# Kernel tuning notes

Hardware: AMD Instinct MI355X
Metric: run time of the kernel (lower is better)

Reference implementation:

```python
import math
import jax, jax.numpy as jnp
from jax import lax

D_MODEL = 1024
BATCH = 8
SEQ = 2048
DEPTH = 4
DEC_BATCH = 128
DEC_SEQ = 1

N_META = 16
N_MIXERS = 2
N_SSD_LAYERS = (DEPTH + 1) // 2
N_LRU_LAYERS = DEPTH // 2
CONV_WIDTH = 4
EPS = 1e-6
SSD_EXPAND = 2
D_INNER = SSD_EXPAND * D_MODEL
SSD_HEAD_DIM = 64
SSD_HEADS = D_INNER // SSD_HEAD_DIM
SSD_GROUPS = 8
SSD_HPG = SSD_HEADS // SSD_GROUPS
SSD_STATE = 128
SSD_CHUNK = 128
SSD_CONV_DIM = D_INNER + 2 * SSD_GROUPS * SSD_STATE
SSD_IN_DIM = D_INNER + SSD_CONV_DIM + SSD_HEADS
D_RNN = D_MODEL
LRU_BLOCKS = 8
LRU_BLOCK_W = D_RNN // LRU_BLOCKS
LRU_C = 8.0
D_FF = 4 * D_MODEL


def rms_norm(x, g):
    xf = x.astype(jnp.float32)
    y = xf * lax.rsqrt(jnp.mean(xf * xf, axis=-1, keepdims=True) + EPS)
    return (y * g.astype(jnp.float32)).astype(x.dtype)


def causal_conv(x, prev, w, b):
    L = x.shape[1]
    xp = jnp.concatenate([prev.astype(x.dtype), x], axis=1)
    out = b + sum(xp[:, k:k + L] * w[k] for k in range(CONV_WIDTH))
    return out, xp[:, -(CONV_WIDTH - 1):]


def segsum_exp(cs):
    Q = cs.shape[-1]
    diff = cs[..., :, None] - cs[..., None, :]
    mask = jnp.tril(jnp.ones((Q, Q), dtype=bool))
    return jnp.where(mask, jnp.exp(jnp.where(mask, diff, 0.0)), 0.0)


def ssd_chunked(xdt, a, Bm, Cm, h0, chunk):
    b, l = xdt.shape[:2]
    nc = l // chunk
    f32 = jnp.float32
    x = xdt.astype(f32).reshape(b, nc, chunk, SSD_GROUPS, SSD_HPG, SSD_HEAD_DIM)
    Bc = Bm.astype(f32).reshape(b, nc, chunk, SSD_GROUPS, SSD_STATE)
    Cc = Cm.astype(f32).reshape(b, nc, chunk, SSD_GROUPS, SSD_STATE)
    ac = a.astype(f32).reshape(b, nc, chunk, SSD_GROUPS, SSD_HPG)
    cs = jnp.cumsum(ac, axis=2)
    Lmat = segsum_exp(jnp.moveaxis(cs, 2, -1))
    cb = jnp.einsum("bclgn,bcsgn->bcgls", Cc, Bc)
    scores = cb[:, :, :, None] * Lmat
    y_diag = jnp.einsum("bcgrls,bcsgrp->bclgrp", scores, x)
    decay_to_end = jnp.exp(cs[:, :, -1:] - cs)
    chunk_states = jnp.einsum("bcsgn,bcsgrp->bcgrpn", Bc, x * decay_to_end[..., None])
    chunk_decay = jnp.exp(cs[:, :, -1])

    def step(h, inp):
        dec, st = inp
        return h * dec[..., None, None] + st, h

    h_init = h0.astype(f32).reshape(b, SSD_GROUPS, SSD_HPG, SSD_HEAD_DIM, SSD_STATE)
    h_final, h_prev = lax.scan(step, h_init, (jnp.moveaxis(chunk_decay, 1, 0), jnp.moveaxis(chunk_states, 1, 0)))
    h_prev = jnp.moveaxis(h_prev, 0, 1)
    y_off = jnp.einsum("bclgn,bcgrpn->bclgrp", Cc, h_prev) * jnp.exp(cs)[..., None]
    y = (y_diag + y_off).reshape(b, l, SSD_HEADS, SSD_HEAD_DIM)
    return y, h_final.reshape(b, SSD_HEADS, SSD_HEAD_DIM, SSD_STATE).astype(h0.dtype)


def ssd_mixer(u, conv_prev, h0, w_in, conv_w, conv_b, dt_bias, a_log, d_skip, norm_g, w_out, n_lead, chunk):
    b, l, _ = u.shape
    proj = u @ w_in
    z = proj[..., :D_INNER]
    xbc = proj[..., D_INNER:D_INNER + SSD_CONV_DIM]
    dt = proj[..., D_INNER + SSD_CONV_DIM:]
    xbc, conv_new = causal_conv(xbc, conv_prev, conv_w, conv_b)
    xbc = jax.nn.silu(xbc)
    xs = xbc[..., :D_INNER].reshape(b, l, SSD_HEADS, SSD_HEAD_DIM)
    Bm = xbc[..., D_INNER:D_INNER + SSD_GROUPS * SSD_STATE].reshape(b, l, SSD_GROUPS, SSD_STATE)
    Cm = xbc[..., D_INNER + SSD_GROUPS * SSD_STATE:].reshape(b, l, SSD_GROUPS, SSD_STATE)
    dt = jax.nn.softplus(dt.astype(jnp.float32) + dt_bias.astype(jnp.float32))
    a = dt * (-jnp.exp(a_log.astype(jnp.float32)))
    xdt = xs.astype(jnp.float32) * dt[..., None]
    if n_lead > 0:
        y1, h = ssd_chunked(xdt[:, :n_lead], a[:, :n_lead], Bm[:, :n_lead], Cm[:, :n_lead], h0, n_lead)
        y2, h = ssd_chunked(xdt[:, n_lead:], a[:, n_lead:], Bm[:, n_lead:], Cm[:, n_lead:], h, chunk)
        y = jnp.concatenate([y1, y2], axis=1)
    else:
        y, h = ssd_chunked(xdt, a, Bm, Cm, h0, chunk)
    y = y + xs.astype(jnp.float32) * d_skip.astype(jnp.float32)[:, None]
    y = y.reshape(b, l, D_INNER) * jax.nn.silu(z.astype(jnp.float32))
    yg = y.reshape(b, l, SSD_GROUPS, D_INNER // SSD_GROUPS)
    yg = yg * lax.rsqrt(jnp.mean(yg * yg, axis=-1, keepdims=True) + EPS)
    y = yg.reshape(b, l, D_INNER) * norm_g.astype(jnp.float32)
    return y.astype(u.dtype) @ w_out, conv_new, h


def rglru_mixer(u, conv_prev, h0, w_in, b_in, conv_w, conv_b, w_a, b_a, w_x, b_x, lam, w_out, b_out):
    b, l, _ = u.shape
    proj = u @ w_in + b_in
    gate = jax.nn.gelu(proj[..., :D_RNN], approximate=True)
    xr, conv_new = causal_conv(proj[..., D_RNN:], conv_prev, conv_w, conv_b)
    xb = xr.reshape(b, l, LRU_BLOCKS, LRU_BLOCK_W)
    r = jax.nn.sigmoid((jnp.einsum("blkc,kcd->blkd", xb, w_a).reshape(b, l, D_RNN) + b_a).astype(jnp.float32))
    i = jax.nn.sigmoid((jnp.einsum("blkc,kcd->blkd", xb, w_x).reshape(b, l, D_RNN) + b_x).astype(jnp.float32))
    log_a = -LRU_C * r * jax.nn.softplus(-lam.astype(jnp.float32))
    a = jnp.exp(log_a)
    mult = jnp.sqrt(-jnp.expm1(2.0 * log_a))
    bterm = mult * i * xr.astype(jnp.float32)
    bterm = bterm.at[:, 0].add(a[:, 0] * h0.astype(jnp.float32))

    def combine(c1, c2):
        a1, b1 = c1
        a2, b2 = c2
        return a1 * a2, a2 * b1 + b2

    _, h = lax.associative_scan(combine, (a, bterm), axis=1)
    y = (h * gate.astype(jnp.float32)).astype(u.dtype)
    return y @ w_out + b_out, conv_new, h[:, -1].astype(h0.dtype)


def sq_relu_mlp(x, w1, w2):
    h = jax.nn.relu(x @ w1)
    return (h * h) @ w2


def trunk(x, ssd_conv, ssd_h, lru_conv, lru_h, n_lead, chunk, p):
    n_ssd_conv, n_ssd_h, n_lru_conv, n_lru_h = [], [], [], []
    for i in range(DEPTH):
        h = rms_norm(x, p["norm_mix_pre"][i])
        j = i // N_MIXERS
        if i % N_MIXERS == 0:
            m, c_new, s_new = ssd_mixer(h, ssd_conv[j], ssd_h[j], p["ssd_w_in"][j], p["ssd_conv_w"][j],
                                        p["ssd_conv_b"][j], p["ssd_dt_bias"][j], p["ssd_a_log"][j],
                                        p["ssd_d"][j], p["ssd_norm"][j], p["ssd_w_out"][j], n_lead, chunk)
            n_ssd_conv.append(c_new)
            n_ssd_h.append(s_new)
        else:
            m, c_new, s_new = rglru_mixer(h, lru_conv[j], lru_h[j], p["lru_w_in"][j], p["lru_b_in"][j],
                                          p["lru_conv_w"][j], p["lru_conv_b"][j], p["lru_w_a"][j],
                                          p["lru_b_a"][j], p["lru_w_x"][j], p["lru_b_x"][j],
                                          p["lru_lambda"][j], p["lru_w_out"][j], p["lru_b_out"][j])
            n_lru_conv.append(c_new)
            n_lru_h.append(s_new)
        x = x + rms_norm(m, p["norm_mix_post"][i])
        h = rms_norm(x, p["norm_ffn_pre"][i])
        x = x + rms_norm(sq_relu_mlp(h, p["ffn_w1"][i], p["ffn_w2"][i]), p["norm_ffn_post"][i])
    return x, jnp.stack(n_ssd_conv), jnp.stack(n_ssd_h), jnp.stack(n_lru_conv), jnp.stack(n_lru_h)


def setup_inputs(seed: int = 0) -> dict:
    key = jax.random.key(seed)
    ks = jax.random.split(key, 40)
    nrm = jax.random.normal
    NA, NB = N_SSD_LAYERS, N_LRU_LAYERS
    dt0 = jnp.exp(jax.random.uniform(ks[10], (NA, SSD_HEADS), minval=math.log(1e-3), maxval=math.log(1e-1)))
    a_pow = jax.random.uniform(ks[20], (NB, D_RNN), minval=0.9, maxval=0.999)
    s = a_pow ** (1.0 / LRU_C)
    return {
        "x_prompt": nrm(ks[0], (BATCH, SEQ, D_MODEL), jnp.float32),
        "x_sample": nrm(ks[1], (DEC_BATCH, DEC_SEQ, D_MODEL), jnp.float32),
        "state_ssd_conv": nrm(ks[2], (NA, DEC_BATCH, CONV_WIDTH - 1, SSD_CONV_DIM), jnp.float32),
        "state_ssd_h": 0.1 * nrm(ks[3], (NA, DEC_BATCH, SSD_HEADS, SSD_HEAD_DIM, SSD_STATE), jnp.float32),
        "state_lru_conv": nrm(ks[4], (NB, DEC_BATCH, CONV_WIDTH - 1, D_RNN), jnp.float32),
        "state_lru_h": 0.5 * nrm(ks[5], (NB, DEC_BATCH, D_RNN), jnp.float32),
        "meta_tokens": nrm(ks[6], (N_META, D_MODEL), jnp.float32),
        "norm_mix_pre": 1.0 + 0.05 * nrm(ks[30], (DEPTH, D_MODEL), jnp.float32),
        "norm_mix_post": 1.0 + 0.05 * nrm(ks[31], (DEPTH, D_MODEL), jnp.float32),
        "norm_ffn_pre": 1.0 + 0.05 * nrm(ks[32], (DEPTH, D_MODEL), jnp.float32),
        "norm_ffn_post": 1.0 + 0.05 * nrm(ks[33], (DEPTH, D_MODEL), jnp.float32),
        "ssd_w_in": nrm(ks[7], (NA, D_MODEL, SSD_IN_DIM), jnp.float32) * D_MODEL ** -0.5,
        "ssd_conv_w": nrm(ks[8], (NA, CONV_WIDTH, SSD_CONV_DIM), jnp.float32) * CONV_WIDTH ** -0.5,
        "ssd_conv_b": 0.02 * nrm(ks[9], (NA, SSD_CONV_DIM), jnp.float32),
        "ssd_dt_bias": dt0 + jnp.log(-jnp.expm1(-dt0)),
        "ssd_a_log": jnp.log(jax.random.uniform(ks[11], (NA, SSD_HEADS), minval=1.0, maxval=16.0)),
        "ssd_d": 1.0 + 0.1 * nrm(ks[12], (NA, SSD_HEADS), jnp.float32),
        "ssd_norm": 1.0 + 0.05 * nrm(ks[13], (NA, D_INNER), jnp.float32),
        "ssd_w_out": nrm(ks[14], (NA, D_INNER, D_MODEL), jnp.float32) * D_INNER ** -0.5,
        "lru_w_in": nrm(ks[15], (NB, D_MODEL, 2 * D_RNN), jnp.float32) * D_MODEL ** -0.5,
        "lru_b_in": 0.02 * nrm(ks[16], (NB, 2 * D_RNN), jnp.float32),
        "lru_conv_w": nrm(ks[17], (NB, CONV_WIDTH, D_RNN), jnp.float32) * CONV_WIDTH ** -0.5,
        "lru_conv_b": 0.02 * nrm(ks[18], (NB, D_RNN), jnp.float32),
        "lru_w_a": nrm(ks[19], (NB, LRU_BLOCKS, LRU_BLOCK_W, LRU_BLOCK_W), jnp.float32) * LRU_BLOCK_W ** -0.5,
        "lru_b_a": 0.02 * nrm(ks[21], (NB, D_RNN), jnp.float32),
        "lru_w_x": nrm(ks[22], (NB, LRU_BLOCKS, LRU_BLOCK_W, LRU_BLOCK_W), jnp.float32) * LRU_BLOCK_W ** -0.5,
        "lru_b_x": 0.02 * nrm(ks[23], (NB, D_RNN), jnp.float32),
        "lru_lambda": jnp.log(s / (1.0 - s)),
        "lru_w_out": nrm(ks[24], (NB, D_RNN, D_MODEL), jnp.float32) * D_RNN ** -0.5,
# ... rest of the reference not shown
```

## Files before the change

### kernel.hip

```cpp
#include <hip/hip_runtime.h>
#include <hip/hip_cooperative_groups.h>
#include <cstdio>
#include <cstdint>
namespace cg = cooperative_groups;

constexpr int DM = 1024, NB = 8, SEQ = 2048, NMETA = 16, LP = SEQ + NMETA  , NS = 128;
constexpr int TP = NB * LP  , T = TP + NS  ;
constexpr int DI = 2048, HD = 64, NH = 32, NG = 8, NST = 128, CONVD = 4096, INDIM = 6176, DFF = 4096, DR = 1024;
constexpr int ZXW = 6144;
constexpr int NPAD_SSD = 6400;
constexpr int NSEQ = NB + NS;
constexpr float EPS = 1e-6f;

constexpr size_t O_YP = 0, O_YS = O_YP + (size_t)NB * SEQ * DM, O_PSC = O_YS + (size_t)NS * DM, O_PSH = O_PSC + (size_t)2 * NB * 3 * CONVD,
                 O_PLC = O_PSH + (size_t)2 * NB * NH * HD * NST, O_PLH = O_PLC + (size_t)2 * NB * 3 * DR, O_SSC = O_PLH + (size_t)2 * NB * DR,
                 O_SSH = O_SSC + (size_t)2 * NS * 3 * CONVD, O_SLC = O_SSH + (size_t)2 * NS * NH * HD * NST, O_SLH = O_SLC + (size_t)2 * NS * 3 * DR,
                 O_END = O_SLH + (size_t)2 * NS * DR;

enum { I_XP = 0, I_XS, I_SSC, I_SSH, I_SLC, I_SLH, I_META, I_NMPRE, I_NMPOST, I_NFPRE, I_NFPOST, I_SWIN, I_SCW, I_SCB, I_SDTB, I_SALOG, I_SD, I_SNORM, I_SWOUT,
       I_LWIN, I_LBIN, I_LCW, I_LCB, I_LWA, I_LBA, I_LWX, I_LBX, I_LLAM, I_LWOUT, I_LBOUT, I_W1, I_W2, N_IN };

#ifndef SUBREP
#define SUBREP 0
#endif
// ... 420 lines not shown
#pragma unroll
            for (int j = 0; j < 4; ++j) ((GAS v2u*)(XB + (size_t)r * DM))[lane + 64 * j] = (v2u){pk2(x[j].x * rsx, x[j].y * rsx), pk2(x[j].z * rsx, x[j].w * rsx)};
        } else {
            float* dst = nullptr;
            if (r < TP) { const int b = r / LP, t = r % LP; if (t >= NMETA) dst = a.out + O_YP + ((size_t)b * SEQ + (t - NMETA)) * DM; }
            else dst = a.out + O_YS + (size_t)(r - TP) * DM;
            if (dst) {
#pragma unroll
                for (int j = 0; j < 4; ++j) ((GAS v4f*)dst)[lane + 64 * j] = x[j]; }
        }
    }
}


#ifndef SUBREP
#define SUBREP 0
#endif
typedef short bf16x8 __attribute__((ext_vector_type(8)));
typedef short bf16x4 __attribute__((ext_vector_type(4)));
constexpr int NCH = 17, N_CITEMS = NB * NCH * NG;
constexpr int YSP = 264;
constexpr int XS = 136;
constexpr size_t SC_CST = 0;
constexpr size_t SC_HPREV = SC_CST + (size_t)NB * NCH * NH * HD * NST * 2;
constexpr size_t SC_DEC = SC_HPREV + (size_t)NB * NCH * NH * HD * NST * 2;
constexpr size_t SC_END = SC_DEC + 65536;
static_assert(SC_END <= 400 * MiB, "ssd scratch");

struct SsdItem { int b, c, g, Q, row0; };
__device__ __forceinline__ SsdItem ssd_item(int item) { SsdItem it; it.g = item % NG;
    if (item < NB * 16 * NG) { it.c = 1 + (item / NG) % 16; it.b = item / (NG * 16); } else { it.c = 0; it.b = (item - NB * 16 * NG) / NG; }
    it.Q = it.c == 0 ? NMETA : 128; it.row0 = it.b * LP + (it.c == 0 ? 0 : NMETA + 128 * (it.c - 1)); return it; }

struct DtRaw { float r0, r1; };
__device__ __forceinline__ DtRaw ssd_dt_load(const float* DT, int row0, int Q, int h, int lane) { DtRaw d; d.r0 = 0.f; d.r1 = 0.f;
    if (lane < Q) d.r0 = DT[(size_t)(row0 + lane) * 32 + h];
    if (lane + 64 < Q) d.r1 = DT[(size_t)(row0 + lane + 64) * 32 + h];
    return d; }
__device__ __forceinline__ float ssd_dt_finish(const DtRaw dr, int Q, float dtb, float Aneg, LAS float* dtl, LAS float* csl, int lane) {
    float d0 = 0.f, d1 = 0.f;
    if (lane < Q) d0 = softplus_f(dr.r0 + dtb);
    if (lane + 64 < Q) d1 = softplus_f(dr.r1 + dtb);
    float a0 = d0 * Aneg, a1 = d1 * Aneg;
#pragma unroll
    for (int o = 1; o < 64; o <<= 1) { const float t0 = __shfl_up(a0, o), t1 = __shfl_up(a1, o); if (lane >= o) { a0 += t0; a1 += t1; } }
    const float tot0 = __shfl(a0, 63); a1 += tot0;
    const float tot = __shfl(a1, 63);
    dtl[lane] = d0; dtl[lane + 64] = d1; csl[lane] = a0; csl[lane + 64] = a1;
    return tot;
}
__device__ __forceinline__ float ssd_dt_cs(const float* DT, int row0, int Q, int h, float dtb, float Aneg, LAS float* dtl, LAS float* csl, int lane) {
    return ssd_dt_finish(ssd_dt_load(DT, row0, Q, h, lane), Q, dtb, Aneg, dtl, csl, lane); }


__device__ __forceinline__ float bf_elem(const v4u& w, int k) { const unsigned x = k < 2 ? w.x : k < 4 ? w.y : k < 6 ? w.z : w.w; return (k & 1) ? bfhi(x) : bflo(x); }
struct NoMid { __device__ __forceinline__ void operator()() const {} };
template <bool ROWMAJOR, class Mid>
__device__ __forceinline__ void ssd_conv_lane(const bf16* src  , bool hasprev, const float* cw, const float* cb, int cc, LAS bf16* dst, float* cso  , int Q, const Mid& mid) {
    v4u raw[19];
#pragma unroll
    for (int i = 0; i < 3; ++i) { const v4u t = *(const GAS v4u*)(src + (ptrdiff_t)(hasprev ? i - 3 : 0) * ZXW); raw[i] = hasprev ? t : (v4u){0u, 0u, 0u, 0u}; }
#pragma unroll
    for (int i = 0; i < 16; ++i) raw[3 + i] = *(const GAS v4u*)(src + (size_t)i * ZXW);
    v4f wv[4][2], bv[2];
#pragma unroll
    for (int t = 0; t < 4; ++t) { wv[t][0] = *(const GAS v4f*)(cw + (size_t)t * CONVD + cc); wv[t][1] = *(const GAS v4f*)(cw + (size_t)t * CONVD + cc + 4); }
    bv[0] = *(const GAS v4f*)(cb + cc); bv[1] = *(const GAS v4f*)(cb + cc + 4);
    mid();
    if (cso) {
#pragma unroll
        for (int i = 0; i < 3; ++i) { float* o = cso + (size_t)i * CONVD + cc; const v4u w = raw[16 + i];
            *(GAS v4f*)o = (v4f){bflo(w.x), bfhi(w.x), bflo(w.y), bfhi(w.y)}; *(GAS v4f*)(o + 4) = (v4f){bflo(w.z), bfhi(w.z), bflo(w.w), bfhi(w.w)}; } }
#pragma unroll
    for (int kp = 0; kp < 4; ++kp) { const int k = 2 * kp;
        const v2f w0 = (v2f){wv[0][k >> 2][k & 3], wv[0][k >> 2][(k & 3) + 1]}, w1 = (v2f){wv[1][k >> 2][k & 3], wv[1][k >> 2][(k & 3) + 1]},
                  w2 = (v2f){wv[2][k >> 2][k & 3], wv[2][k >> 2][(k & 3) + 1]}, w3 = (v2f){wv[3][k >> 2][k & 3], wv[3][k >> 2][(k & 3) + 1]}, bb = (v2f){bv[k >> 2][k & 3], bv[k >> 2][(k & 3) + 1]};
#define RAW2(i) ((v2f){bf_elem(raw[i], k), bf_elem(raw[i], k + 1)})
        v2f x0 = RAW2(0), x1 = RAW2(1), x2 = RAW2(2);
        unsigned pa[4], pb[4]; v2f pv = (v2f){0.f, 0.f}; LAS bf16* d0 = dst + k * XS; LAS bf16* d1 = d0 + XS;
#pragma unroll
        for (int i = 0; i < 16; ++i) { const v2f x3 = RAW2(3 + i);
            const v2f t = bb + w0 * x0 + w1 * x1 + w2 * x2 + w3 * x3;
            v2f e; e.x = __expf(-t.x); e.y = __expf(-t.y); e = e + 1.0f;
            v2f rr; rr.x = __builtin_amdgcn_rcpf(e.x); rr.y = __builtin_amdgcn_rcpf(e.y);
            const v2f v = t * rr;
            if (!ROWMAJOR) { if (i & 1) { pa[(i >> 1) & 3] = pg8::cvt_pk_bf16(pv.x, v.x); pb[(i >> 1) & 3] = pg8::cvt_pk_bf16(pv.y, v.y);
                    if ((i & 7) == 7) { *(LAS v4u*)(d0 + (i - 7)) = (v4u){pa[0], pa[1], pa[2], pa[3]}; *(LAS v4u*)(d1 + (i - 7)) = (v4u){pb[0], pb[1], pb[2], pb[3]}; } } else pv = v; }
            else *(LAS unsigned*)(dst + i * XS + k) = pg8::cvt_pk_bf16(v.x, v.y);
            x0 = x1; x1 = x2; x2 = x3; }
#undef RAW2
        if (!ROWMAJOR && Q < 32) { *(LAS v4u*)(d0 + 16) = (v4u){0u, 0u, 0u, 0u}; *(LAS v4u*)(d0 + 24) = (v4u){0u, 0u, 0u, 0u}; *(LAS v4u*)(d1 + 16) = (v4u){0u, 0u, 0u, 0u}; *(LAS v4u*)(d1 + 24) = (v4u){0u, 0u, 0u, 0u}; }
        __builtin_amdgcn_sched_barrier(0); }
}
template <bool SA, class Mid>
__device__ __forceinline__ void ssd_conv_tile(const bf16* ZX, int row0, int g, int Q, bool hasprev, const float* cw, const float* cb, LAS bf16* XT, LAS bf16* Bd, LAS bf16* Cs,
                                              float* cso_base, int lane, int wave, const Mid& mid) {
    const int cg = lane & 31, rh = lane >> 5, wq = wave & 3, s0 = 32 * wq + 16 * rh; const bool isx = wave < 4;
    const bool active = s0 < Q && !(!isx && SA && cg >= 16);
    const int cc = isx ? 256 * g + 8 * cg : (cg < 16 ? DI + 128 * g + 8 * cg : DI + NG * NST + 128 * g + 8 * (cg - 16));
    const bf16* src = ZX + (size_t)(row0 + s0) * ZXW + DI + cc;
    float* cso = (cso_base && s0 + 16 == Q) ? cso_base : nullptr;
    if (isx) { if (active) ssd_conv_lane<false>(src, hasprev || s0 > 0, cw, cb, cc, XT + (8 * cg) * XS + s0, cso, Q, mid); }
    else if (SA) { if (active) ssd_conv_lane<false>(src, hasprev || s0 > 0, cw, cb, cc, Bd + (8 * cg) * XS + s0, cso, Q, NoMid()); }
    else { if (active) ssd_conv_lane<true>(src, hasprev || s0 > 0, cw, cb, cc, (cg < 16 ? Bd + 8 * cg : Cs + 8 * (cg - 16)) + s0 * XS, cso, Q, NoMid()); }
}

__device__ __forceinline__ void ssd_phase_a(unsigned char* ws, float* out, LAS unsigned char* lds, int j, int tid, int lane, int wave) {
    const bf16* ZX = (const bf16*)(ws + WS_ZX); const float* DT = (const float*)(ws + WS_DT); bf16* YN = (bf16*)(ws + WS_YN);
    bf16* CST = (bf16*)(ws + WS_SCR + SC_CST); float* DEC = (float*)(ws + WS_SCR + SC_DEC);
    const float* cw = arg_in(I_SCW) + (size_t)j * 4 * CONVD; const float* cb = arg_in(I_SCB) + (size_t)j * CONVD;
    const float* dtbias = arg_in(I_SDTB) + j * NH; const float* alog = arg_in(I_SALOG) + j * NH; const float* dsk = arg_in(I_SD) + j * NH;
    LAS bf16* XWT = (LAS bf16*)lds;
    LAS bf16* BT = XWT + 256 * XS;
    LAS float* DTL = (LAS float*)(BT + 128 * XS);
    LAS float* CSL = DTL + 512;
    LAS float* WL = CSL + 512;
    const int tid0 = tid;
    const int n_all = N_CITEMS + NS * NG, n_ext = (SUBREP & 4) ? n_all + NS * NG : (SUBREP & 32) ? n_all + 1024 : n_all;
    for (int item_ = blockIdx.x; item_ < n_ext; item_ += gridDim.x) {
        const int item = item_ < n_all ? item_ : (SUBREP & 32) ? item_ - n_all : item_ - NS * NG;
        int tid = tid0; asm volatile("" : "+v"(tid));
        const int lane = tid & 63, fr = lane & 15, fq = lane >> 4;
        __syncthreads();
        if (item < N_CITEMS) {
            const SsdItem it = ssd_item(item); const int Q = it.Q;
            ssd_conv_tile<true>(ZX, it.row0, it.g, Q, it.c > 0, cw, cb, XWT, BT, nullptr, nullptr, lane, wave, NoMid());
            if (SUBREP & 1) { asm volatile("" ::: "memory"); ssd_conv_tile<true>(ZX, it.row0, it.g, Q, it.c > 0, cw, cb, XWT, BT, nullptr, nullptr, lane, wave, NoMid()); }
            if (wave >= 4) { const int hh = wave - 4, h = 4 * it.g + hh;
                const float tot = ssd_dt_cs(DT, it.row0, Q, h, dtbias[h], -__expf(alog[h]), DTL + hh * 128, CSL + hh * 128, lane);
                LDS_WAIT();
                WL[hh * 128 + lane] = DTL[hh * 128 + lane] * __expf(tot - CSL[hh * 128 + lane]);
                WL[hh * 128 + lane + 64] = DTL[hh * 128 + lane + 64] * __expf(tot - CSL[hh * 128 + lane + 64]);
                if (lane == 0) DEC[(it.b * NCH + it.c) * NH + h] = __expf(tot); }
            __syncthreads();
            for (int rep_ = 0; rep_ < ((SUBREP & 2) ? 2 : 1); ++rep_) { asm volatile("" ::: "memory");
            pg8::f32x4 acc[2][8];
#pragma unroll
            for (int mi = 0; mi < 2; ++mi)
#pragma unroll
                for (int ni = 0; ni < 8; ++ni) acc[mi][ni] = (pg8::f32x4){0.f, 0.f, 0.f, 0.f};
            const int nkb = Q < 32 ? 1 : Q / 32;
            for (int kb = 0; kb < nkb; ++kb) {
                bf16x8 a[2], bq[8];
#pragma unroll
                for (int mi = 0; mi < 2; ++mi) a[mi] = *(const LAS bf16x8*)(XWT + (32 * wave + 16 * mi + fr) * XS + 32 * kb + 8 * fq);
                { const LAS float* wlp = WL + (wave >> 1) * 128 + 32 * kb + 8 * fq;
                  const v4f wa = *(const LAS v4f*)wlp, wb = *(const LAS v4f*)(wlp + 4);
#pragma unroll
                  for (int mi = 0; mi < 2; ++mi) { const v4u xa = __builtin_bit_cast(v4u, a[mi]);
                      a[mi] = __builtin_bit_cast(bf16x8, (v4u){pg8::cvt_pk_bf16(bflo(xa.x) * wa.x, bfhi(xa.x) * wa.y), pg8::cvt_pk_bf16(bflo(xa.y) * wa.z, bfhi(xa.y) * wa.w),
                                                               pg8::cvt_pk_bf16(bflo(xa.z) * wb.x, bfhi(xa.z) * wb.y), pg8::cvt_pk_bf16(bflo(xa.w) * wb.z, bfhi(xa.w) * wb.w)}); } }
#pragma unroll
                for (int ni = 0; ni < 8; ++ni) bq[ni] = *(const LAS bf16x8*)(BT + (16 * ni + fr) * XS + 32 * kb + 8 * fq);
#pragma unroll
                for (int mi = 0; mi < 2; ++mi)
#pragma unroll
                    for (int ni = 0; ni < 8; ++ni) acc[mi][ni] = __builtin_amdgcn_mfma_f32_16x16x32_bf16(bq[ni], a[mi], acc[mi][ni], 0, 0, 0);
            }
            { LAS bf16* stg = XWT + (32 * wave) * XS;
#pragma unroll
              for (int mi = 0; mi < 2; ++mi)
#pragma unroll
                for (int ni = 0; ni < 8; ++ni) *(LAS v2u*)(stg + (16 * mi + fr) * XS + 16 * ni + 4 * fq) = (v2u){pg8::cvt_pk_bf16(acc[mi][ni][0], acc[mi][ni][1]), pg8::cvt_pk_bf16(acc[mi][ni][2], acc[mi][ni][3])};
              const int hp0 = 32 * wave, h = 4 * it.g + (hp0 >> 6), p0 = hp0 & 63;
              bf16* dstb = CST + ((((size_t)(it.b * NCH + it.c) * NH + h) * HD + p0) * NST);
#pragma unroll
              for (int i = 0; i < 8; ++i) { const int rr = 4 * i + (lane >> 4), c16 = lane & 15;
                  *(GAS v4u*)(dstb + rr * NST + 8 * c16) = *(const LAS v4u*)(stg + rr * XS + 8 * c16); } }
            }
        } else {
            const int si = (item - N_CITEMS) / NG, g = (item - N_CITEMS) % NG, row = TP + si;
            LAS float* xs = (LAS float*)lds; LAS float* Bsm = xs + 256; LAS float* Csm = Bsm + 128; LAS float* dtv = Csm + 128; LAS float* dAv = dtv + 4; LAS float* yv = dAv + 4;
            { const int cc = tid < 256 ? 256 * g + tid : (tid < 384 ? DI + 128 * g + (tid - 256) : DI + NG * NST + 128 * g + (tid - 384));
              const float* sp = arg_in(I_SSC) + (((size_t)j * NS + si) * 3) * CONVD + cc;
              const float s0 = sp[0], s1 = sp[CONVD], s2 = sp[2 * CONVD], x3 = bf2f(ZX[(size_t)row * ZXW + DI + cc]);
              const float v = silu_f(cb[cc] + cw[cc] * s0 + cw[CONVD + cc] * s1 + cw[2 * CONVD + cc] * s2 + cw[3 * CONVD + cc] * x3);
              xs[tid] = v;
              float* op = out + O_SSC + (((size_t)j * NS + si) * 3) * CONVD + cc; op[0] = s1; op[CONVD] = s2; op[2 * CONVD] = x3; }
            if (tid < 4) { const int h = 4 * g + tid; const float d = softplus_f(DT[(size_t)row * 32 + h] + dtbias[h]); dtv[tid] = d; dAv[tid] = __expf(-d * __expf(alog[h])); }
            __syncthreads();
            v2u zz_ = (v2u){0u, 0u}; if (wave == 0) zz_ = *(const GAS v2u*)(ZX + (size_t)row * ZXW + 256 * g + 4 * lane);
            { const int r = wave >> 1, h = 4 * g + r; const float d = dtv[r], dA = dAv[r], Dh = dsk[h];
              const v2f Bv = *(const LAS v2f*)(Bsm + 2 * lane), Cv = *(const LAS v2f*)(Csm + 2 * lane);
              const float* h0 = arg_in(I_SSH) + ((((size_t)j * NS + si) * NH + h) * HD + 32 * (wave & 1)) * NST; float* ho = out + O_SSH + ((((size_t)j * NS + si) * NH + h) * HD + 32 * (wave & 1)) * NST;
              LAS float* PR = (LAS float*)(lds + 8192) + wave * (32 * 65);
              v2f hv[32];
// ... 23 lines not shown
    const bf16* CST = (const bf16*)(ws + WS_SCR + SC_CST); const float* DEC = (const float*)(ws + WS_SCR + SC_DEC); bf16* HPREV = (bf16*)(ws + WS_SCR + SC_HPREV);
    constexpr int PER_B = NH * HD * NST / 8;
    for (int idx = blockIdx.x * NTHR + tid; idx < NB * PER_B; idx += gridDim.x * NTHR) {
        const int b = idx / PER_B, e = (idx % PER_B) * 8, h = e / (HD * NST);
        v4f H0 = (v4f){0.f, 0.f, 0.f, 0.f}, H1 = H0;
#pragma unroll 4
        for (int c = 0; c < NCH; ++c) {
            const size_t off = (size_t)(b * NCH + c) * (NH * HD * NST) + e;
            if (c > 0) *(GAS v4u*)(HPREV + off) = (v4u){pk2(H0.x, H0.y), pk2(H0.z, H0.w), pk2(H1.x, H1.y), pk2(H1.z, H1.w)};
            const float dec = DEC[(b * NCH + c) * NH + h];
            const v4u sw = *(const GAS v4u*)(CST + off); const v4f s0 = (v4f){bflo(sw.x), bfhi(sw.x), bflo(sw.y), bfhi(sw.y)}, s1 = (v4f){bflo(sw.z), bfhi(sw.z), bflo(sw.w), bfhi(sw.w)};
            H0 = H0 * dec + s0; H1 = H1 * dec + s1;
        }
        float* op = out + O_PSH + ((size_t)j * NB + b) * (NH * HD * NST) + e;
        *(GAS v4f*)op = H0; *(GAS v4f*)(op + 4) = H1;
    }
}

__device__ __forceinline__ void ssd_phase_c(unsigned char* ws, float* out, LAS unsigned char* lds, int j, int tid0, int, int wave) {
    const bf16* ZX = (const bf16*)(ws + WS_ZX); const float* DT = (const float*)(ws + WS_DT); bf16* YN = (bf16*)(ws + WS_YN);
    const bf16* HPREV = (const bf16*)(ws + WS_SCR + SC_HPREV);
    const float* cw = arg_in(I_SCW) + (size_t)j * 4 * CONVD; const float* cb = arg_in(I_SCB) + (size_t)j * CONVD;
    const float* dtbias = arg_in(I_SDTB) + j * NH; const float* alog = arg_in(I_SALOG) + j * NH; const float* dsk = arg_in(I_SD) + j * NH;
    LAS bf16* XT = (LAS bf16*)lds;
    LAS bf16* Bs = XT + 256 * XS;
    LAS bf16* Cs = Bs + 128 * XS;
    LAS float* DTL = (LAS float*)(Cs + 128 * XS);
    LAS float* CSL = DTL + 512;
    for (int item = blockIdx.x; item < N_CITEMS; item += gridDim.x) {
        const SsdItem it = ssd_item(item); const int Q = it.Q;
        int tid = tid0; asm volatile("" : "+v"(tid));
        const int lane = tid & 63, fr = lane & 15, fq = lane >> 4;
        __syncthreads();
        const bool fuse = Q == 128; DtRaw dr; dr.r0 = 0.f; dr.r1 = 0.f;
        const float dtb_ = dtbias[4 * it.g + (wave & 3)], an_ = -__expf(alog[4 * it.g + (wave & 3)]);
        if (wave < 4) { const int h = 4 * it.g + wave; if (fuse) dr = ssd_dt_load(DT, it.row0, Q, h, lane); else (void)ssd_dt_cs(DT, it.row0, Q, h, dtb_, an_, DTL + wave * 128, CSL + wave * 128, lane); }
        { float* cso = (it.c == NCH - 1) ? out + O_PSC + (((size_t)j * NB + it.b) * 3) * CONVD : nullptr;
          auto mid = [&]() { if (fuse) (void)ssd_dt_finish(dr, Q, dtb_, an_, DTL + wave * 128, CSL + wave * 128, lane); };
          ssd_conv_tile<false>(ZX, it.row0, it.g, Q, it.c > 0, cw, cb, XT, Bs, Cs, cso, lane, wave, mid); }
        __syncthreads();
        const int l0 = 16 * wave, nlt = Q / 16;
        pg8::f32x4 ST[8];
        if (l0 < Q) {
            bf16x8 cf[4];
#pragma unroll
            for (int kb = 0; kb < 4; ++kb) cf[kb] = *(const LAS bf16x8*)(Cs + (l0 + fr) * XS + 32 * kb + 8 * fq);
#pragma unroll
            for (int t = 0; t < 8; ++t) { ST[t] = (pg8::f32x4){0.f, 0.f, 0.f, 0.f};
                if (t <= wave) {
#pragma unroll
                    for (int kb = 0; kb < 4; ++kb) { const bf16x8 bfrag = *(const LAS bf16x8*)(Bs + (16 * t + fr) * XS + 32 * kb + 8 * fq);
                        ST[t] = __builtin_amdgcn_mfma_f32_16x16x32_bf16(bfrag, cf[kb], ST[t], 0, 0, 0); } } }
        }
        __syncthreads();
        LAS bf16* CBL = Bs;
        if (l0 < Q) {
#pragma unroll
            for (int t = 0; t < 8; ++t) if (t <= wave) *(LAS v2u*)(CBL + (l0 + fr) * XS + 16 * t + 4 * fq) = (v2u){pk2(ST[t][0], ST[t][1]), pk2(ST[t][2], ST[t][3])};
        }
        const int r = wave >> 1, ph = wave & 1, h = 4 * it.g + r, hp0 = 64 * r + 32 * ph;
        const bool hasprev = it.c > 0;
        bf16x8 hf[2][4];
        if (hasprev) { const bf16* hpb = HPREV + ((((size_t)(it.b * NCH + it.c) * NH + h) * HD) + 32 * ph + fr) * NST + 8 * fq;
#pragma unroll
            for (int pt = 0; pt < 2; ++pt)
#pragma unroll
                for (int kb = 0; kb < 4; ++kb) hf[pt][kb] = *(const GAS bf16x8*)(hpb + (size_t)(16 * pt) * NST + 32 * kb); }
        __syncthreads();
        const LAS float* csr = CSL + r * 128; const LAS float* dtr = DTL + r * 128; const float Dh = dsk[h];
        float csl[8];
#pragma unroll
        for (int u = 0; u < 8; ++u) csl[u] = csr[(16 * u + fr) & 127];
        pg8::f32x4 ay[2][8];
#pragma unroll
        for (int u = 0; u < 8; ++u) { ay[0][u] = (pg8::f32x4){0.f, 0.f, 0.f, 0.f}; ay[1][u] = ay[0][u]; }
        const int zl = lane >> 2, zck = lane & 3;
        const bf16* zb = ZX + (size_t)(it.row0 + zl) * ZXW + 256 * it.g + hp0 + 8 * zck;
        LAS unsigned char* stg = (LAS unsigned char*)(XT + hp0 * XS);
        const int stg_lin = zl * 64 + 16 * (zck ^ ((zl >> 2) & 3));
        const int stg_acc = fr * 64 + 8 * (fq & 1);
        const int stg_x = (fr >> 2) & 3, stg_c = fq >> 1;
#pragma unroll
        for (int kb = 0; kb < 4; ++kb) if (32 * kb < Q) {
            bf16x8 xf[2];
#pragma unroll
            for (int pt = 0; pt < 2; ++pt) xf[pt] = *(const LAS bf16x8*)(XT + (hp0 + 16 * pt + fr) * XS + 32 * kb + 8 * fq);
            const v4f c0 = *(const LAS v4f*)(csr + 32 * kb + 8 * fq), c1 = *(const LAS v4f*)(csr + 32 * kb + 8 * fq + 4);
            const v4f d0 = *(const LAS v4f*)(dtr + 32 * kb + 8 * fq), d1 = *(const LAS v4f*)(dtr + 32 * kb + 8 * fq + 4);
            const float csv[8] = {c0.x, c0.y, c0.z, c0.w, c1.x, c1.y, c1.z, c1.w}, dtv[8] = {d0.x, d0.y, d0.z, d0.w, d1.x, d1.y, d1.z, d1.w};
#pragma unroll
            for (int u = 2 * kb; u < 8; ++u) if (u < nlt) {
                const v4u raw = *(const LAS v4u*)(CBL + (16 * u + fr) * XS + 32 * kb + 8 * fq);
                const float cbv[8] = {bflo(raw.x), bfhi(raw.x), bflo(raw.y), bfhi(raw.y), bflo(raw.z), bfhi(raw.z), bflo(raw.w), bfhi(raw.w)};
                const int lrow = 16 * u + fr; float e[8];
#pragma unroll
                for (int jj = 0; jj < 8; ++jj) { const int sidx = 32 * kb + 8 * fq + jj; e[jj] = (sidx <= lrow && sidx < Q) ? cbv[jj] * __expf(csl[u] - csv[jj]) * dtv[jj] : 0.f;
                    if (sidx == lrow) e[jj] += Dh; }
                const bf16x8 sf = __builtin_bit_cast(bf16x8, (v4u){pk2(e[0], e[1]), pk2(e[2], e[3]), pk2(e[4], e[5]), pk2(e[6], e[7])});
#pragma unroll
                for (int pt = 0; pt < 2; ++pt) ay[pt][u] = __builtin_amdgcn_mfma_f32_16x16x32_bf16(xf[pt], sf, ay[pt][u], 0, 0, 0);
            }
            __builtin_amdgcn_sched_barrier(0);
        }
        if (hasprev) {
#pragma unroll
            for (int u = 0; u < 8; ++u) { const float ecs = __expf(csl[u]); pg8::f32x4 ao0 = (pg8::f32x4){0.f, 0.f, 0.f, 0.f}, ao1 = ao0;
#pragma unroll
                for (int kb = 0; kb < 4; ++kb) { const bf16x8 cfr = *(const LAS bf16x8*)(Cs + (16 * u + fr) * XS + 32 * kb + 8 * fq);
                    ao0 = __builtin_amdgcn_mfma_f32_16x16x32_bf16(hf[0][kb], cfr, ao0, 0, 0, 0); ao1 = __builtin_amdgcn_mfma_f32_16x16x32_bf16(hf[1][kb], cfr, ao1, 0, 0, 0); }
                ay[0][u] = ay[0][u] + ao0 * ecs; ay[1][u] = ay[1][u] + ao1 * ecs; } }
        __builtin_amdgcn_sched_barrier(0);
        v2u zz[2][8];
        { v4u zr[8];
#pragma unroll
          for (int i = 0; i < 8; ++i) zr[i] = *(const GAS v4u*)(zb + (size_t)(16 * (i < nlt ? i : 0)) * ZXW);
#pragma unroll
          for (int i = 0; i < 8; ++i) *(LAS v4u*)(stg + 1024 * i + stg_lin) = zr[i]; }
#pragma unroll
        for (int u = 0; u < 8; ++u)
#pragma unroll
            for (int pt = 0; pt < 2; ++pt) zz[pt][u] = *(const LAS v2u*)(stg + 1024 * u + stg_acc + 16 * ((2 * pt + stg_c) ^ stg_x));
        float ssq[8];
#pragma unroll
        for (int u = 0; u < 8; ++u) { ssq[u] = 0.f; if (u < nlt) {
#pragma unroll
            for (int pt = 0; pt < 2; ++pt) { const v2u zw = zz[pt][u]; const float zf[4] = {bflo(zw.x), bfhi(zw.x), bflo(zw.y), bfhi(zw.y)};
#pragma unroll
                for (int q = 0; q < 4; ++q) { const float y = ay[pt][u][q] * silu_f(zf[q]); ay[pt][u][q] = y; ssq[u] += y * y; } }
            ssq[u] += xor16_f(ssq[u], lane); ssq[u] += xor32_f(ssq[u], lane); } }
        LAS float* SSQ = CSL + 512;
        if (fq == 0) {
#pragma unroll
            for (int u = 0; u < 8; ++u) if (u < nlt) SSQ[wave * 128 + 16 * u + fr] = ssq[u]; }
        __syncthreads();
        {
#pragma unroll
            for (int u = 0; u < 8; ++u) if (u < nlt) { float tsum = SSQ[(2 * fq) * 128 + 16 * u + fr] + SSQ[(2 * fq + 1) * 128 + 16 * u + fr];
                tsum += xor16_f(tsum, lane); tsum += xor32_f(tsum, lane);
                const float rs = rsqrtf(tsum * (1.f / 256.f) + EPS);
#pragma unroll
                for (int pt = 0; pt < 2; ++pt) *(LAS v2u*)(stg + 1024 * u + stg_acc + 16 * ((2 * pt + stg_c) ^ stg_x)) = (v2u){pk2(ay[pt][u][0] * rs, ay[pt][u][1] * rs), pk2(ay[pt][u][2] * rs, ay[pt][u][3] * rs)}; }
            bf16* yb = YN + (size_t)(it.row0 + zl) * DI + 256 * it.g + hp0 + 8 * zck;
#pragma unroll
            for (int i = 0; i < 8; ++i) if (i < nlt) *(GAS v4u*)(yb + (size_t)(16 * i) * DI) = *(const LAS v4u*)(stg + 1024 * i + stg_lin); }
    }
}

constexpr size_t SC_LSUM = 0;
constexpr size_t SC_LSUB = SC_LSUM + (size_t)NB * NCH * DR * 2 * 4;
constexpr size_t SC_LAB = SC_LSUB + (size_t)NB * NCH * 8 * DR * 2 * 4;
template <bool FINAL>
__device__ __forceinline__ void lru_phase(unsigned char* ws, float* out, LAS unsigned char* lds, int j, int tid0, int, int wave) {
    const bf16* G = (const bf16*)(ws + WS_ZX); const bf16* XRAW = G + (size_t)T * DR; bf16* YL = (bf16*)(ws + WS_YN);
    const bf16* WAX = (const bf16*)(ws + WS_W) + WE_LRU0 + (size_t)j * WE_LEND + WE_LAX;
    float* LSUM = (float*)(ws + WS_SCR + SC_LSUM); float* LSUB = (float*)(ws + WS_SCR + SC_LSUB); unsigned* LAB = (unsigned*)(ws + WS_SCR + SC_LAB); const float* LCF = (const float*)(ws + WS_LCF) + (size_t)j * DR;
    const float* cw = arg_in(I_LCW) + (size_t)j * 4 * DR; const float* cb = arg_in(I_LCB) + (size_t)j * DR;
    const float* ba = arg_in(I_LBA) + (size_t)j * DR; const float* bx = arg_in(I_LBX) + (size_t)j * DR;
    LAS bf16* WL = (LAS bf16*)lds;
    LAS bf16* XR = WL + 256 * XS;
    LAS bf16* GL = XR + 128 * XS;
    LAS float* WSUM = (LAS float*)(GL + 128 * XS);
    LAS float* CHC = WSUM + 8 * 128 * 2;
    const int nitems = FINAL ? N_CITEMS + 8 : N_CITEMS;
    int kb_staged = -1;
    bool srep_ = false;
    for (int item = blockIdx.x; item < nitems; item += gridDim.x) {
        int tid = tid0; asm volatile("" : "+v"(tid));
        const int lane = tid & 63, fr = lane & 15, fq = lane >> 4;
        const bool samp = item >= N_CITEMS;
        int b = 0, c = -1, kb, Q = 128, row0 = TP;
        if (!samp) { const SsdItem it = ssd_item(item); kb = it.g; c = it.c; b = it.b; Q = it.Q; row0 = it.row0; }
        else kb = item - N_CITEMS;
        if (FINAL && !samp) {
            const int c4 = tid & 31, rg = tid >> 5, nrg = Q / 8, r0 = 8 * rg, dg4 = kb * 128 + 4 * c4;
            LAS float* QS = (LAS float*)lds;
            LAS float* HINL = QS + 16 * 128 * 2;
            __syncthreads();
            v4u ab[8]; v2u gq[8];
            v2f cs_[NCH - 1];
// ... 571 lines not shown
```

Measured before the change: 2.863 ms.

## Swizzle SSD conv LDS tiles and restructure row-major conv stores

Applies an XOR swizzle to the column chunks of the transposed X/B tiles written by the SSD causal conv, and updates every MFMA operand read to the same swizzle, to reduce LDS bank conflicts. The row-major conv path now computes all four channel pairs per row and issues one 16-byte LDS store instead of four 4-byte stores. It also drops the trick that overlapped the dt softplus/cumsum with the conv loads via a mid-callback, returning to a separate dt pass before the conv. More indexing math and possible register pressure are the trade-offs.

Result: no change. 2.858 ms (-0.2%).

```diff
diff --git a/kernel.hip b/kernel.hip
--- a/kernel.hip
+++ b/kernel.hip
@@ -476,15 +476,10 @@
     if (item < NB * 16 * NG) { it.c = 1 + (item / NG) % 16; it.b = item / (NG * 16); } else { it.c = 0; it.b = (item - NB * 16 * NG) / NG; }
     it.Q = it.c == 0 ? NMETA : 128; it.row0 = it.b * LP + (it.c == 0 ? 0 : NMETA + 128 * (it.c - 1)); return it; }
 
-struct DtRaw { float r0, r1; };
-__device__ __forceinline__ DtRaw ssd_dt_load(const float* DT, int row0, int Q, int h, int lane) { DtRaw d; d.r0 = 0.f; d.r1 = 0.f;
-    if (lane < Q) d.r0 = DT[(size_t)(row0 + lane) * 32 + h];
-    if (lane + 64 < Q) d.r1 = DT[(size_t)(row0 + lane + 64) * 32 + h];
-    return d; }
-__device__ __forceinline__ float ssd_dt_finish(const DtRaw dr, int Q, float dtb, float Aneg, LAS float* dtl, LAS float* csl, int lane) {
+__device__ __forceinline__ float ssd_dt_cs(const float* DT, int row0, int Q, int h, float dtb, float Aneg, LAS float* dtl, LAS float* csl, int lane) {
     float d0 = 0.f, d1 = 0.f;
-    if (lane < Q) d0 = softplus_f(dr.r0 + dtb);
-    if (lane + 64 < Q) d1 = softplus_f(dr.r1 + dtb);
+    if (lane < Q) d0 = softplus_f(DT[(size_t)(row0 + lane) * 32 + h] + dtb);
+    if (lane + 64 < Q) d1 = softplus_f(DT[(size_t)(row0 + lane + 64) * 32 + h] + dtb);
     float a0 = d0 * Aneg, a1 = d1 * Aneg;
 #pragma unroll
     for (int o = 1; o < 64; o <<= 1) { const float t0 = __shfl_up(a0, o), t1 = __shfl_up(a1, o); if (lane >= o) { a0 += t0; a1 += t1; } }
@@ -493,14 +488,12 @@
     dtl[lane] = d0; dtl[lane + 64] = d1; csl[lane] = a0; csl[lane + 64] = a1;
     return tot;
 }
-__device__ __forceinline__ float ssd_dt_cs(const float* DT, int row0, int Q, int h, float dtb, float Aneg, LAS float* dtl, LAS float* csl, int lane) {
-    return ssd_dt_finish(ssd_dt_load(DT, row0, Q, h, lane), Q, dtb, Aneg, dtl, csl, lane); }
 
 
 __device__ __forceinline__ float bf_elem(const v4u& w, int k) { const unsigned x = k < 2 ? w.x : k < 4 ? w.y : k < 6 ? w.z : w.w; return (k & 1) ? bfhi(x) : bflo(x); }
-struct NoMid { __device__ __forceinline__ void operator()() const {} };
-template <bool ROWMAJOR, class Mid>
-__device__ __forceinline__ void ssd_conv_lane(const bf16* src  , bool hasprev, const float* cw, const float* cb, int cc, LAS bf16* dst, float* cso  , int Q, const Mid& mid) {
+#define XT_SWZ(row) (((row) >> 4) & 7)
+template <bool ROWMAJOR>
+__device__ __forceinline__ void ssd_conv_lane(const bf16* src  , bool hasprev, const float* cw, const float* cb, int cc, LAS bf16* dst, int s0, int swz, float* cso  , int Q) {
     v4u raw[19];
 #pragma unroll
     for (int i = 0; i < 3; ++i) { const v4u t = *(const GAS v4u*)(src + (ptrdiff_t)(hasprev ? i - 3 : 0) * ZXW); raw[i] = hasprev ? t : (v4u){0u, 0u, 0u, 0u}; }
@@ -510,43 +503,61 @@
 #pragma unroll
     for (int t = 0; t < 4; ++t) { wv[t][0] = *(const GAS v4f*)(cw + (size_t)t * CONVD + cc); wv[t][1] = *(const GAS v4f*)(cw + (size_t)t * CONVD + cc + 4); }
     bv[0] = *(const GAS v4f*)(cb + cc); bv[1] = *(const GAS v4f*)(cb + cc + 4);
-    mid();
     if (cso) {
 #pragma unroll
         for (int i = 0; i < 3; ++i) { float* o = cso + (size_t)i * CONVD + cc; const v4u w = raw[16 + i];
             *(GAS v4f*)o = (v4f){bflo(w.x), bfhi(w.x), bflo(w.y), bfhi(w.y)}; *(GAS v4f*)(o + 4) = (v4f){bflo(w.z), bfhi(w.z), bflo(w.w), bfhi(w.w)}; } }
-#pragma unroll
-    for (int kp = 0; kp < 4; ++kp) { const int k = 2 * kp;
-        const v2f w0 = (v2f){wv[0][k >> 2][k & 3], wv[0][k >> 2][(k & 3) + 1]}, w1 = (v2f){wv[1][k >> 2][k & 3], wv[1][k >> 2][(k & 3) + 1]},
-                  w2 = (v2f){wv[2][k >> 2][k & 3], wv[2][k >> 2][(k & 3) + 1]}, w3 = (v2f){wv[3][k >> 2][k & 3], wv[3][k >> 2][(k & 3) + 1]}, bb = (v2f){bv[k >> 2][k & 3], bv[k >> 2][(k & 3) + 1]};
 #define RAW2(i) ((v2f){bf_elem(raw[i], k), bf_elem(raw[i], k + 1)})
-        v2f x0 = RAW2(0), x1 = RAW2(1), x2 = RAW2(2);
-        unsigned pa[4], pb[4]; v2f pv = (v2f){0.f, 0.f}; LAS bf16* d0 = dst + k * XS; LAS bf16* d1 = d0 + XS;
-#pragma unroll
-        for (int i = 0; i < 16; ++i) { const v2f x3 = RAW2(3 + i);
-            const v2f t = bb + w0 * x0 + w1 * x1 + w2 * x2 + w3 * x3;
-            v2f e; e.x = __expf(-t.x); e.y = __expf(-t.y); e = e + 1.0f;
-            v2f rr; rr.x = __builtin_amdgcn_rcpf(e.x); rr.y = __builtin_amdgcn_rcpf(e.y);
-            const v2f v = t * rr;
-            if (!ROWMAJOR) { if (i & 1) { pa[(i >> 1) & 3] = pg8::cvt_pk_bf16(pv.x, v.x); pb[(i >> 1) & 3] = pg8::cvt_pk_bf16(pv.y, v.y);
-                    if ((i & 7) == 7) { *(LAS v4u*)(d0 + (i - 7)) = (v4u){pa[0], pa[1], pa[2], pa[3]}; *(LAS v4u*)(d1 + (i - 7)) = (v4u){pb[0], pb[1], pb[2], pb[3]}; } } else pv = v; }
-            else *(LAS unsigned*)(dst + i * XS + k) = pg8::cvt_pk_bf16(v.x, v.y);
-            x0 = x1; x1 = x2; x2 = x3; }
+#define CW2(t) ((v2f){wv[t][k >> 2][k & 3], wv[t][k >> 2][(k & 3) + 1]})
+    if (!ROWMAJOR) {
+        const int c0 = s0 >> 3;
+#pragma unroll
+        for (int kp = 0; kp < 4; ++kp) { const int k = 2 * kp;
+            const v2f w0 = CW2(0), w1 = CW2(1), w2 = CW2(2), w3 = CW2(3), bb = (v2f){bv[k >> 2][k & 3], bv[k >> 2][(k & 3) + 1]};
+            v2f x0 = RAW2(0), x1 = RAW2(1), x2 = RAW2(2);
+            unsigned pa[4], pb[4]; v2f pv = (v2f){0.f, 0.f}; LAS bf16* d0 = dst + k * XS; LAS bf16* d1 = d0 + XS;
+#pragma unroll
+            for (int i = 0; i < 16; ++i) { const v2f x3 = RAW2(3 + i);
+                const v2f t = bb + w0 * x0 + w1 * x1 + w2 * x2 + w3 * x3;
+                v2f e; e.x = __expf(-t.x); e.y = __expf(-t.y); e = e + 1.0f;
+                v2f rr; rr.x = __builtin_amdgcn_rcpf(e.x); rr.y = __builtin_amdgcn_rcpf(e.y);
+                const v2f v = t * rr;
+                if (i & 1) { pa[(i >> 1) & 3] = pg8::cvt_pk_bf16(pv.x, v.x); pb[(i >> 1) & 3] = pg8::cvt_pk_bf16(pv.y, v.y);
+                    if ((i & 7) == 7) { const int co = 8 * ((c0 + (i >> 3)) ^ swz); *(LAS v4u*)(d0 + co) = (v4u){pa[0], pa[1], pa[2], pa[3]}; *(LAS v4u*)(d1 + co) = (v4u){pb[0], pb[1], pb[2], pb[3]}; } } else pv = v;
+                x0 = x1; x1 = x2; x2 = x3; }
+            if (Q < 32) { const int z0 = 8 * ((c0 + 2) ^ swz), z1 = 8 * ((c0 + 3) ^ swz);
+                *(LAS v4u*)(d0 + z0) = (v4u){0u, 0u, 0u, 0u}; *(LAS v4u*)(d0 + z1) = (v4u){0u, 0u, 0u, 0u}; *(LAS v4u*)(d1 + z0) = (v4u){0u, 0u, 0u, 0u}; *(LAS v4u*)(d1 + z1) = (v4u){0u, 0u, 0u, 0u}; }
+            __builtin_amdgcn_sched_barrier(0); }
+    } else {
+        v2f xa[4], xb[4], xc[4];
+#pragma unroll
+        for (int kp = 0; kp < 4; ++kp) { const int k = 2 * kp; xa[kp] = RAW2(0); xb[kp] = RAW2(1); xc[kp] = RAW2(2); }
+#pragma unroll
+        for (int i = 0; i < 16; ++i) { unsigned o[4];
+#pragma unroll
+            for (int kp = 0; kp < 4; ++kp) { const int k = 2 * kp; const v2f x3 = RAW2(3 + i);
+                const v2f t = (v2f){bv[k >> 2][k & 3], bv[k >> 2][(k & 3) + 1]} + CW2(0) * xa[kp] + CW2(1) * xb[kp] + CW2(2) * xc[kp] + CW2(3) * x3;
+                v2f e; e.x = __expf(-t.x); e.y = __expf(-t.y); e = e + 1.0f;
+                v2f rr; rr.x = __builtin_amdgcn_rcpf(e.x); rr.y = __builtin_amdgcn_rcpf(e.y);
+                const v2f v = t * rr; o[kp] = pg8::cvt_pk_bf16(v.x, v.y);
+                xa[kp] = xb[kp]; xb[kp] = xc[kp]; xc[kp] = x3; }
+            *(LAS v4u*)(dst + i * XS) = (v4u){o[0], o[1], o[2], o[3]};
+            if ((i & 3) == 3) __builtin_amdgcn_sched_barrier(0); }
+    }
+#undef CW2
 #undef RAW2
-        if (!ROWMAJOR && Q < 32) { *(LAS v4u*)(d0 + 16) = (v4u){0u, 0u, 0u, 0u}; *(LAS v4u*)(d0 + 24) = (v4u){0u, 0u, 0u, 0u}; *(LAS v4u*)(d1 + 16) = (v4u){0u, 0u, 0u, 0u}; *(LAS v4u*)(d1 + 24) = (v4u){0u, 0u, 0u, 0u}; }
-        __builtin_amdgcn_sched_barrier(0); }
-}
-template <bool SA, class Mid>
+}
+template <bool SA>
 __device__ __forceinline__ void ssd_conv_tile(const bf16* ZX, int row0, int g, int Q, bool hasprev, const float* cw, const float* cb, LAS bf16* XT, LAS bf16* Bd, LAS bf16* Cs,
-                                              float* cso_base, int lane, int wave, const Mid& mid) {
+                                              float* cso_base, int lane, int wave) {
     const int cg = lane & 31, rh = lane >> 5, wq = wave & 3, s0 = 32 * wq + 16 * rh; const bool isx = wave < 4;
     const bool active = s0 < Q && !(!isx && SA && cg >= 16);
     const int cc = isx ? 256 * g + 8 * cg : (cg < 16 ? DI + 128 * g + 8 * cg : DI + NG * NST + 128 * g + 8 * (cg - 16));
     const bf16* src = ZX + (size_t)(row0 + s0) * ZXW + DI + cc;
     float* cso = (cso_base && s0 + 16 == Q) ? cso_base : nullptr;
-    if (isx) { if (active) ssd_conv_lane<false>(src, hasprev || s0 > 0, cw, cb, cc, XT + (8 * cg) * XS + s0, cso, Q, mid); }
-    else if (SA) { if (active) ssd_conv_lane<false>(src, hasprev || s0 > 0, cw, cb, cc, Bd + (8 * cg) * XS + s0, cso, Q, NoMid()); }
-    else { if (active) ssd_conv_lane<true>(src, hasprev || s0 > 0, cw, cb, cc, (cg < 16 ? Bd + 8 * cg : Cs + 8 * (cg - 16)) + s0 * XS, cso, Q, NoMid()); }
+    if (isx) { if (active) ssd_conv_lane<false>(src, hasprev || s0 > 0, cw, cb, cc, XT + (8 * cg) * XS, s0, XT_SWZ(8 * cg), cso, Q); }
+    else if (SA) { if (active) ssd_conv_lane<false>(src, hasprev || s0 > 0, cw, cb, cc, Bd + (8 * cg) * XS, s0, XT_SWZ(8 * cg), cso, Q); }
+    else { if (active) ssd_conv_lane<true>(src, hasprev || s0 > 0, cw, cb, cc, (cg < 16 ? Bd + 8 * cg : Cs + 8 * (cg - 16)) + s0 * XS, s0, 0, cso, Q); }
 }
 
 __device__ __forceinline__ void ssd_phase_a(unsigned char* ws, float* out, LAS unsigned char* lds, int j, int tid, int lane, int wave) {
@@ -568,8 +579,8 @@
         __syncthreads();
         if (item < N_CITEMS) {
             const SsdItem it = ssd_item(item); const int Q = it.Q;
-            ssd_conv_tile<true>(ZX, it.row0, it.g, Q, it.c > 0, cw, cb, XWT, BT, nullptr, nullptr, lane, wave, NoMid());
-            if (SUBREP & 1) { asm volatile("" ::: "memory"); ssd_conv_tile<true>(ZX, it.row0, it.g, Q, it.c > 0, cw, cb, XWT, BT, nullptr, nullptr, lane, wave, NoMid()); }
+            ssd_conv_tile<true>(ZX, it.row0, it.g, Q, it.c > 0, cw, cb, XWT, BT, nullptr, nullptr, lane, wave);
+            if (SUBREP & 1) { asm volatile("" ::: "memory"); ssd_conv_tile<true>(ZX, it.row0, it.g, Q, it.c > 0, cw, cb, XWT, BT, nullptr, nullptr, lane, wave); }
             if (wave >= 4) { const int hh = wave - 4, h = 4 * it.g + hh;
                 const float tot = ssd_dt_cs(DT, it.row0, Q, h, dtbias[h], -__expf(alog[h]), DTL + hh * 128, CSL + hh * 128, lane);
                 LDS_WAIT();
@@ -587,7 +598,7 @@
             for (int kb = 0; kb < nkb; ++kb) {
                 bf16x8 a[2], bq[8];
 #pragma unroll
-                for (int mi = 0; mi < 2; ++mi) a[mi] = *(const LAS bf16x8*)(XWT + (32 * wave + 16 * mi + fr) * XS + 32 * kb + 8 * fq);
+                for (int mi = 0; mi < 2; ++mi) a[mi] = *(const LAS bf16x8*)(XWT + (32 * wave + 16 * mi + fr) * XS + 8 * ((4 * kb + fq) ^ XT_SWZ(32 * wave + 16 * mi)));
                 { const LAS float* wlp = WL + (wave >> 1) * 128 + 32 * kb + 8 * fq;
                   const v4f wa = *(const LAS v4f*)wlp, wb = *(const LAS v4f*)(wlp + 4);
 #pragma unroll
@@ -595,7 +606,7 @@
                       a[mi] = __builtin_bit_cast(bf16x8, (v4u){pg8::cvt_pk_bf16(bflo(xa.x) * wa.x, bfhi(xa.x) * wa.y), pg8::cvt_pk_bf16(bflo(xa.y) * wa.z, bfhi(xa.y) * wa.w),
                                                                pg8::cvt_pk_bf16(bflo(xa.z) * wb.x, bfhi(xa.z) * wb.y), pg8::cvt_pk_bf16(bflo(xa.w) * wb.z, bfhi(xa.w) * wb.w)}); } }
 #pragma unroll
-                for (int ni = 0; ni < 8; ++ni) bq[ni] = *(const LAS bf16x8*)(BT + (16 * ni + fr) * XS + 32 * kb + 8 * fq);
+                for (int ni = 0; ni < 8; ++ni) bq[ni] = *(const LAS bf16x8*)(BT + (16 * ni + fr) * XS + 8 * ((4 * kb + fq) ^ XT_SWZ(16 * ni)));
 #pragma unroll
                 for (int mi = 0; mi < 2; ++mi)
 #pragma unroll
@@ -685,12 +696,10 @@
         int tid = tid0; asm volatile("" : "+v"(tid));
         const int lane = tid & 63, fr = lane & 15, fq = lane >> 4;
         __syncthreads();
-        const bool fuse = Q == 128; DtRaw dr; dr.r0 = 0.f; dr.r1 = 0.f;
-        const float dtb_ = dtbias[4 * it.g + (wave & 3)], an_ = -__expf(alog[4 * it.g + (wave & 3)]);
-        if (wave < 4) { const int h = 4 * it.g + wave; if (fuse) dr = ssd_dt_load(DT, it.row0, Q, h, lane); else (void)ssd_dt_cs(DT, it.row0, Q, h, dtb_, an_, DTL + wave * 128, CSL + wave * 128, lane); }
+        if (wave < 4) { const int h = 4 * it.g + wave; (void)ssd_dt_cs(DT, it.row0, Q, h, dtbias[h], -__expf(alog[h]), DTL + wave * 128, CSL + wave * 128, lane); }
         { float* cso = (it.c == NCH - 1) ? out + O_PSC + (((size_t)j * NB + it.b) * 3) * CONVD : nullptr;
-          auto mid = [&]() { if (fuse) (void)ssd_dt_finish(dr, Q, dtb_, an_, DTL + wave * 128, CSL + wave * 128, lane); };
-          ssd_conv_tile<false>(ZX, it.row0, it.g, Q, it.c > 0, cw, cb, XT, Bs, Cs, cso, lane, wave, mid); }
+          ssd_conv_tile<false>(ZX, it.row0, it.g, Q, it.c > 0, cw, cb, XT, Bs, Cs, cso, lane, wave);
+          if (SUBREP & 8) { asm volatile("" ::: "memory"); ssd_conv_tile<false>(ZX, it.row0, it.g, Q, it.c > 0, cw, cb, XT, Bs, Cs, cso, lane, wave); } }
         __syncthreads();
         const int l0 = 16 * wave, nlt = Q / 16;
         pg8::f32x4 ST[8];
@@ -737,7 +746,7 @@
         for (int kb = 0; kb < 4; ++kb) if (32 * kb < Q) {
             bf16x8 xf[2];
 #pragma unroll
-            for (int pt = 0; pt < 2; ++pt) xf[pt] = *(const LAS bf16x8*)(XT + (hp0 + 16 * pt + fr) * XS + 32 * kb + 8 * fq);
+            for (int pt = 0; pt < 2; ++pt) xf[pt] = *(const LAS bf16x8*)(XT + (hp0 + 16 * pt + fr) * XS + 8 * ((4 * kb + fq) ^ XT_SWZ(hp0 + 16 * pt)));
             const v4f c0 = *(const LAS v4f*)(csr + 32 * kb + 8 * fq), c1 = *(const LAS v4f*)(csr + 32 * kb + 8 * fq + 4);
             const v4f d0 = *(const LAS v4f*)(dtr + 32 * kb + 8 * fq), d1 = *(const LAS v4f*)(dtr + 32 * kb + 8 * fq + 4);
             const float csv[8] = {c0.x, c0.y, c0.z, c0.w, c1.x, c1.y, c1.z, c1.w}, dtv[8] = {d0.x, d0.y, d0.z, d0.w, d1.x, d1.y, d1.z, d1.w};
@@ -798,6 +807,7 @@
             for (int i = 0; i < 8; ++i) if (i < nlt) *(GAS v4u*)(yb + (size_t)(16 * i) * DI) = *(const LAS v4u*)(stg + 1024 * i + stg_lin); }
     }
 }
+
 
 constexpr size_t SC_LSUM = 0;
 constexpr size_t SC_LSUB = SC_LSUM + (size_t)NB * NCH * DR * 2 * 4;
```
